# Optimization experiments

Measured on AMD Instinct MI355X. Metric: run time of the kernel, lower is better.

## Reference

```python
import math
import numpy as np
import jax
import jax.numpy as jnp
from jax import lax

D_MODEL = 1024
BATCH = 8
SEQ = 4096
DEPTH = 1

HEAD_DIM = 64
ROPE_THETA = 10000.0
NORM_EPS = 1e-6
NEG_INF = -1e30

DIFF_HEADS = 4
DIFF_V_DIM = 2 * HEAD_DIM
DIFF_WIDTH = DIFF_HEADS * DIFF_V_DIM
Q_BLOCK = 128

NSA_HEADS = 8
NSA_KV_GROUPS = 2
NSA_HEADS_PER_GROUP = NSA_HEADS // NSA_KV_GROUPS
NSA_WIDTH = NSA_HEADS * HEAD_DIM
KV_COLS = NSA_KV_GROUPS * HEAD_DIM
CMP_BLOCK = 32
CMP_STRIDE = 16
CMP_HIDDEN = 4 * HEAD_DIM
SLC_BLOCK = 64
SLC_TOPK = 16
WINDOW = 512
NSA_Q_BLOCK = 64
N_BRANCHES = 3

MIX_WIDTH = DIFF_WIDTH + NSA_WIDTH
IN_COLS = 2 * DIFF_HEADS * 2 * HEAD_DIM + DIFF_WIDTH + NSA_WIDTH + 6 * KV_COLS + NSA_HEADS * N_BRANCHES
D_FF = ((8 * D_MODEL + 3 * 256 - 1) // (3 * 256)) * 256


def rms_norm(x, g):
    xf = x.astype(jnp.float32)
    y = xf * lax.rsqrt(jnp.mean(xf * xf, axis=-1, keepdims=True) + NORM_EPS)
    return (y * g.astype(jnp.float32)).astype(x.dtype)


def rope_tables(S):
    inv = 1.0 / (ROPE_THETA ** (jnp.arange(0, HEAD_DIM, 2, dtype=jnp.float32) / HEAD_DIM))
    ang = jnp.arange(S, dtype=jnp.float32)[:, None] * inv[None, :]
    return jnp.cos(ang), jnp.sin(ang)


def apply_rope(x, cos, sin):
    x1, x2 = jnp.split(x, 2, axis=-1)
    c = cos.astype(x.dtype)
    s = sin.astype(x.dtype)
    return jnp.concatenate([x1 * c - x2 * s, x1 * s + x2 * c], axis=-1)


def masked_softmax(s, mask):
    p = jax.nn.softmax(jnp.where(mask, s, NEG_INF), axis=-1)
    return jnp.where(mask, p, 0.0)


def diff_attention(q, k, v, lam):
    B, H, _, S, d = q.shape
    scale = d ** -0.5
    kpos = jnp.arange(S)

    def block(i):
        s0 = i * Q_BLOCK
        qb = lax.dynamic_slice_in_dim(q, s0, Q_BLOCK, axis=3)
        s = jnp.einsum('bhmqd,bhmkd->bhmqk', qb, k).astype(jnp.float32) * scale
        qpos = s0 + jnp.arange(Q_BLOCK)
        mask = kpos[None, :] <= qpos[:, None]
        p = jax.nn.softmax(jnp.where(mask, s, NEG_INF), axis=-1)
        a = p[:, :, 0] - lam * p[:, :, 1]
        return jnp.einsum('bhqk,bhke->bhqe', a.astype(v.dtype), v)

    o = lax.map(block, jnp.arange(S // Q_BLOCK))
    return o.transpose(1, 0, 3, 2, 4).reshape(B, S, H, v.shape[-1])


def compress_tokens(t, tok_idx, pos, w1, w2):
    blocks = t[:, :, tok_idx] + pos.astype(t.dtype)
    flat = blocks.reshape(blocks.shape[0], blocks.shape[1], blocks.shape[2], -1)
    return jax.nn.silu(flat @ w1) @ w2


def selection_overlap(n_cmp, n_sel):
    c0 = np.arange(n_cmp)[:, None] * CMP_STRIDE
    s0 = np.arange(n_sel)[None, :] * SLC_BLOCK
    ov = np.clip(np.minimum(c0 + CMP_BLOCK, s0 + SLC_BLOCK) - np.maximum(c0, s0), 0, None)
    return (ov / CMP_BLOCK).astype(np.float32)


def nsa_attention(q, kc_tok, vc_tok, ks, vs, kw, vw, gates,
                  k_pos, k_w1, k_w2, v_pos, v_w1, v_w2):
    B, G, Hg, S, d = q.shape
    dt = q.dtype
    scale = d ** -0.5
    QB = NSA_Q_BLOCK
    n_cmp = (S - CMP_BLOCK) // CMP_STRIDE + 1
    n_sel = S // SLC_BLOCK
    top_n = min(SLC_TOPK, n_sel)

    tok_idx = np.arange(n_cmp)[:, None] * CMP_STRIDE + np.arange(CMP_BLOCK)[None, :]
    kc = compress_tokens(kc_tok, tok_idx, k_pos, k_w1, k_w2)
    vc = compress_tokens(vc_tok, tok_idx, v_pos, v_w1, v_w2)
    cmp_end = jnp.asarray(tok_idx[:, -1])
    overlap = jnp.asarray(selection_overlap(n_cmp, n_sel))

    ks_blk = ks.reshape(B, G, n_sel, SLC_BLOCK, d)
    vs_blk = vs.reshape(B, G, n_sel, SLC_BLOCK, d)
    kw_pad = jnp.pad(kw, ((0, 0), (0, 0), (WINDOW, 0), (0, 0)))
    vw_pad = jnp.pad(vw, ((0, 0), (0, 0), (WINDOW, 0), (0, 0)))
    gather_blocks = jax.vmap(jax.vmap(lambda t, i: t[i]))
    blk = jnp.arange(n_sel)

    def block(i):
        s0 = i * QB
        qb = lax.dynamic_slice_in_dim(q, s0, QB, axis=3)
        gb = lax.dynamic_slice_in_dim(gates, s0, QB, axis=3)
        qpos = s0 + jnp.arange(QB)

        sc = jnp.einsum('bghqd,bgnd->bghqn', qb, kc).astype(jnp.float32) * scale
        pc = masked_softmax(sc, cmp_end[None, :] <= qpos[:, None])
        o_cmp = jnp.einsum('bghqn,bgnd->bghqd', pc.astype(dt), vc)

        imp = jnp.einsum('bghqn,nj->bgqj', pc, overlap)
        cur = qpos // SLC_BLOCK
        valid = blk[None, :] * SLC_BLOCK <= qpos[:, None]
        forced = (blk[None, :] == 0) | (blk[None, :] == cur[:, None]) | (blk[None, :] == cur[:, None] - 1)
        imp = jnp.where(forced, jnp.inf, jnp.where(valid, imp, -jnp.inf))
        _, sel = lax.top_k(imp, top_n)
        kg = gather_blocks(ks_blk, sel)
        vg = gather_blocks(vs_blk, sel)
        tpos = sel[..., None] * SLC_BLOCK + jnp.arange(SLC_BLOCK)
        smask = (tpos <= qpos[:, None, None]).reshape(B, G, 1, QB, top_n * SLC_BLOCK)
        ss = jnp.einsum('bghqd,bgqnld->bghqnl', qb, kg).astype(jnp.float32) * scale
        ps = masked_softmax(ss.reshape(B, G, Hg, QB, top_n * SLC_BLOCK), smask)
        o_slc = jnp.einsum('bghqm,bgqmd->bghqd', ps.astype(dt),
                           vg.reshape(B, G, QB, top_n * SLC_BLOCK, d))

        kwb = lax.dynamic_slice_in_dim(kw_pad, s0, WINDOW + QB, axis=2)
        vwb = lax.dynamic_slice_in_dim(vw_pad, s0, WINDOW + QB, axis=2)
        wpos = s0 - WINDOW + jnp.arange(WINDOW + QB)
        wmask = (wpos[None, :] <= qpos[:, None]) & (wpos[None, :] > qpos[:, None] - WINDOW) & (wpos[None, :] >= 0)
        sw = jnp.einsum('bghqd,bgkd->bghqk', qb, kwb).astype(jnp.float32) * scale
        pw = masked_softmax(sw, wmask)
        o_win = jnp.einsum('bghqk,bgkd->bghqd', pw.astype(dt), vwb)

        return gb[..., 0:1] * o_cmp + gb[..., 1:2] * o_slc + gb[..., 2:3] * o_win

    o = lax.map(block, jnp.arange(S // QB))
    return o.transpose(1, 0, 4, 2, 3, 5).reshape(B, S, G * Hg * d)


def hybrid_mixer(h, layer, w_in, lambda_q1, lambda_k1, lambda_q2, lambda_k2, diff_subln,
                 k_cmp_pos, k_cmp_w1, k_cmp_w2, v_cmp_pos, v_cmp_w1, v_cmp_w2, w_out):
    B, S, _ = h.shape
    cos, sin = rope_tables(S)
    proj = h @ w_in
    sizes = [DIFF_HEADS * 2 * HEAD_DIM, DIFF_HEADS * 2 * HEAD_DIM, DIFF_WIDTH, NSA_WIDTH,
             KV_COLS, KV_COLS, KV_COLS, KV_COLS, KV_COLS, KV_COLS, NSA_HEADS * N_BRANCHES]
    dq, dk, dv, nq, kc, vc, ks, vs, kw, vw, gt = jnp.split(
        proj, np.cumsum(sizes)[:-1].tolist(), axis=-1)

    dq = apply_rope(dq.reshape(B, S, DIFF_HEADS, 2, HEAD_DIM).transpose(0, 2, 3, 1, 4), cos, sin)
    dk = apply_rope(dk.reshape(B, S, DIFF_HEADS, 2, HEAD_DIM).transpose(0, 2, 3, 1, 4), cos, sin)
    dv = dv.reshape(B, S, DIFF_HEADS, DIFF_V_DIM).transpose(0, 2, 1, 3)
    lam_init = 0.8 - 0.6 * math.exp(-0.3 * layer)
    f32 = jnp.float32
    lam = (jnp.exp(jnp.sum(lambda_q1.astype(f32) * lambda_k1.astype(f32)))
           - jnp.exp(jnp.sum(lambda_q2.astype(f32) * lambda_k2.astype(f32))) + lam_init)
    o_diff = diff_attention(dq, dk, dv, lam)
    o_diff = (rms_norm(o_diff, diff_subln) * (1.0 - lam_init)).reshape(B, S, DIFF_WIDTH)

    def q_heads(t):
        return t.reshape(B, S, NSA_KV_GROUPS, NSA_HEADS_PER_GROUP, HEAD_DIM).transpose(0, 2, 3, 1, 4)

    def kv_heads(t):
        return t.reshape(B, S, NSA_KV_GROUPS, HEAD_DIM).transpose(0, 2, 1, 3)

    nq = apply_rope(q_heads(nq), cos, sin)
    kc = apply_rope(kv_heads(kc), cos, sin)
    ks = apply_rope(kv_heads(ks), cos, sin)
    kw = apply_rope(kv_heads(kw), cos, sin)
    gates = jax.nn.sigmoid(gt.reshape(B, S, NSA_KV_GROUPS, NSA_HEADS_PER_GROUP, N_BRANCHES)
                           .transpose(0, 2, 3, 1, 4))
    o_nsa = nsa_attention(nq, kc, kv_heads(vc), ks, kv_heads(vs), kw, kv_heads(vw), gates,
                          k_cmp_pos, k_cmp_w1, k_cmp_w2, v_cmp_pos, v_cmp_w1, v_cmp_w2)

    return jnp.concatenate([o_diff, o_nsa], axis=-1) @ w_out


def setup_inputs(seed: int = 0) -> dict:
    key = jax.random.key(seed)
    k = jax.random.split(key, 24)
    L = DEPTH

    def nrm(kk, shape, scale):
        return jax.random.normal(kk, shape, jnp.float32) * scale

    def gain(kk, n):
        return 1.0 + 0.05 * jax.random.normal(kk, (L, n), jnp.float32)

    cmp_in = CMP_BLOCK * HEAD_DIM
    return {
        'x': nrm(k[0], (BATCH, SEQ, D_MODEL), 1.0),
        'attn_pre_norm': gain(k[1], D_MODEL),
        'w_in': nrm(k[2], (L, D_MODEL, IN_COLS), D_MODEL ** -0.5),
        'lambda_q1': nrm(k[3], (L, HEAD_DIM), 0.1),
        'lambda_k1': nrm(k[4], (L, HEAD_DIM), 0.1),
        'lambda_q2': nrm(k[5], (L, HEAD_DIM), 0.1),
        'lambda_k2': nrm(k[6], (L, HEAD_DIM), 0.1),
        'diff_subln': gain(k[7], DIFF_V_DIM),
        'k_cmp_pos': nrm(k[8], (L, CMP_BLOCK, HEAD_DIM), 0.1),
        'k_cmp_w1': nrm(k[9], (L, cmp_in, CMP_HIDDEN), cmp_in ** -0.5),
        'k_cmp_w2': nrm(k[10], (L, CMP_HIDDEN, HEAD_DIM), CMP_HIDDEN ** -0.5),
        'v_cmp_pos': nrm(k[11], (L, CMP_BLOCK, HEAD_DIM), 0.1),
        'v_cmp_w1': nrm(k[12], (L, cmp_in, CMP_HIDDEN), cmp_in ** -0.5),
        'v_cmp_w2': nrm(k[13], (L, CMP_HIDDEN, HEAD_DIM), CMP_HIDDEN ** -0.5),
        'w_out': nrm(k[14], (L, MIX_WIDTH, D_MODEL), MIX_WIDTH ** -0.5),
        'attn_post_norm': gain(k[15], D_MODEL),
        'ffn_pre_norm': gain(k[16], D_MODEL),
        'w_gate': nrm(k[17], (L, D_MODEL, D_FF), D_MODEL ** -0.5),
        'w_up': nrm(k[18], (L, D_MODEL, D_FF), D_MODEL ** -0.5),
        'w_down': nrm(k[19], (L, D_FF, D_MODEL), D_FF ** -0.5),
        'ffn_post_norm': gain(k[20], D_MODEL),
    }


def reference(x, attn_pre_norm, w_in, lambda_q1, lambda_k1, lambda_q2, lambda_k2, diff_subln,
              k_cmp_pos, k_cmp_w1, k_cmp_w2, v_cmp_pos, v_cmp_w1, v_cmp_w2, w_out,
              attn_post_norm, ffn_pre_norm, w_gate, w_up, w_down, ffn_post_norm):
    for l in range(DEPTH):
        h = rms_norm(x, attn_pre_norm[l])
        mix = hybrid_mixer(h, l, w_in[l], lambda_q1[l], lambda_k1[l], lambda_q2[l], lambda_k2[l],
                           diff_subln[l], k_cmp_pos[l], k_cmp_w1[l], k_cmp_w2[l],
                           v_cmp_pos[l], v_cmp_w1[l], v_cmp_w2[l], w_out[l])
        x = x + rms_norm(mix, attn_post_norm[l])
        h = rms_norm(x, ffn_pre_norm[l])
        f = (jax.nn.silu(h @ w_gate[l]) * (h @ w_up[l])) @ w_down[l]
        x = x + rms_norm(f, ffn_post_norm[l])
    return x
```

## Files before the change

kernel.hip:

```cpp
#include <hip/hip_runtime.h>
#include <hip/hip_cooperative_groups.h>
#include <cstdio>
#include <cstdint>
namespace cg = cooperative_groups;

#ifndef MULTI_LAUNCH
#define MULTI_LAUNCH 0
#endif
#ifndef PROBE_MODE
#define PROBE_MODE 0
#endif

typedef unsigned short bf16_t;
typedef short bf16x8 __attribute__((ext_vector_type(8)));
typedef short s16x4 __attribute__((ext_vector_type(4)));
typedef float f32x16 __attribute__((ext_vector_type(16)));
typedef float f32x4 __attribute__((ext_vector_type(4)));
typedef float f32x2 __attribute__((ext_vector_type(2)));
typedef unsigned u32x4 __attribute__((ext_vector_type(4)));
typedef unsigned u32x2 __attribute__((ext_vector_type(2)));
typedef __bf16 bf16v2 __attribute__((ext_vector_type(2)));
typedef unsigned long long u64;

#define DI __device__ __forceinline__
// ... 723 lines not shown
        __syncthreads();
        const float* b1 = (const float*)(p.ws + OFF_B1) + kv * 256 + nt * 128;
        bf16_t* HID = (bf16_t*)(p.ws + OFF_HID) + (size_t)(kv * 16 + bg) * 65536 + (size_t)mt * 128 * 256 + nt * 128;
        const float* C0 = (const float*)lds; const float* C1 = (const float*)(lds + HALF_LDS);
#pragma unroll 1
        for (int c = threadIdx.x; c < 2048; c += 512) {
            const int a = c >> 4, ch = c & 15;
            float v[8], v2[8], bb[8]; ld8(C0 + a * CP + ch * 8, v); ld8(C1 + a * CP + ch * 8, v2); ld8(b1 + ch * 8, bb);
#pragma unroll
            for (int e = 0; e < 8; ++e) { const float z = (v[e] + v2[e]) + bb[e]; v[e] = z * sigmoidf(z); }
            *(u32x4*)(HID + (size_t)a * 256 + ch * 8) = pk8(v);
        }
        __syncthreads();
    }
}
DI void phase3(const Params& p, unsigned char* lds) {
    unsigned char* hl = lds + VHALF * HALF_LDS;
    for (int t = blockIdx.x; t < 64; t += gridDim.x) {
        const int kv = t >> 5, bg = (t >> 1) & 15, mt = t & 1, kh = VHALF * 128;
        const bf16_t* A = (const bf16_t*)(p.ws + OFF_HID) + (size_t)(kv * 16 + bg) * 65536 + (size_t)mt * 128 * 256 + kh;
        const bf16_t* B = (const bf16_t*)(p.ws + OFF_W2T) + (size_t)kv * 128 * 256 + kh;
        f32x16 acc[2][2]; zero_acc(acc);
        if (kv == 0) { gemm_main<false>(A, 256, B, 256, 128, acc, hl); acc_to_lds<false>(acc, hl); }
        else { gemm_main<true>(A, 256, B, 256, 128, acc, hl); acc_to_lds<true>(acc, hl); }
        __syncthreads();
        const float* C0 = (const float*)lds; const float* C1 = (const float*)(lds + HALF_LDS);
        if (kv == 0) {
            bf16_t* KC = (bf16_t*)(p.ws + OFF_KCMP) + (size_t)bg * 256 * 64 + (size_t)mt * 128 * 64;
#pragma unroll 1
            for (int c = threadIdx.x; c < 128 * 8; c += 512) {
                const int a = c >> 3, ch = c & 7;
                float v[8], v2[8]; ld8(C0 + a * CP + ch * 8, v); ld8(C1 + a * CP + ch * 8, v2);
#pragma unroll
                for (int e = 0; e < 8; ++e) v[e] += v2[e];
                *(u32x4*)(KC + (size_t)a * 64 + ch * 8) = pk8(v);
            }
        } else {
            bf16_t* VC = (bf16_t*)(p.ws + OFF_VCMPT) + (size_t)bg * 64 * 256;
#pragma unroll 1
            for (int c = threadIdx.x; c < 64 * 16; c += 512) {
                const int a = c >> 4, ch = c & 15;
                const int n = mt * 128 + ch * 8;
                float v[8], v2[8]; ld8(C0 + a * CP + ch * 8, v); ld8(C1 + a * CP + ch * 8, v2);
#pragma unroll
                for (int e = 0; e < 8; ++e) v[e] += v2[e];
                *(u32x4*)(VC + ((size_t)(n >> 6) * 64 + a) * 64 + (n & 63)) = pk8(v);
            }
        }
        __syncthreads();
    }
}

constexpr int KP = 144;
constexpr int VP = 144;
constexpr int KT_BYTES = 64 * KP;
constexpr float SM_C = 0.125f * 1.4426950408889634f;
#define NEG_INF (-__builtin_inff())

template <int DV> struct KVStage { u32x4 k[1]; u32x4 v[DV / 64]; };

template <int DV, bool HAS_V>
DI void kv_gload(KVStage<DV>& st, const bf16_t* __restrict__ Kb, const bf16_t* __restrict__ VTb, int ldv, int key0) {
    const int tid = threadIdx.x;
    st.k[0] = *(const u32x4*)(Kb + (size_t)(key0 + (tid >> 3)) * 64 + (tid & 7) * 8);
    if (HAS_V) {
#pragma unroll
        for (int i = 0; i < DV / 64; ++i) { const int c = tid + 512 * i; st.v[i] = *(const u32x4*)(VTb + (size_t)(key0 >> 6) * (DV * 64) + c * 8); }
    }
}
template <int DV, bool HAS_V>
DI void kv_sstore(const KVStage<DV>& st, unsigned char* buf) {
    const int tid = threadIdx.x;
    *(u32x4*)(buf + (tid >> 3) * KP + (tid & 7) * 16) = st.k[0];
    if (HAS_V) {
#pragma unroll
        for (int i = 0; i < DV / 64; ++i) {
            const int c = tid + 512 * i, kc = c & 7; unsigned char* q = buf + KT_BYTES + (c >> 3) * VP + (kc >> 1) * 32 + (kc & 1) * 8;
            u32x2 lo, hi; lo.x = st.v[i].x; lo.y = st.v[i].y; hi.x = st.v[i].z; hi.y = st.v[i].w;
            *(u32x2*)q = lo; *(u32x2*)(q + 16) = hi;
        }
    }
}
template <int DV, bool HAS_V, class Next, class Body>
DI void kv_loop(unsigned char* lds, const bf16_t* Kb, const bf16_t* VTb, int ldv, int nt, int j0, Next next, Body body, int probe = 0, const KVStage<DV>* pre = nullptr) {
    constexpr int SB = KT_BYTES + (HAS_V ? DV * VP : 0);
    KVStage<DV> st;
    int jn = j0;
    if (pre) { st = *pre; kv_sstore<DV, HAS_V>(st, lds); }
    else if (probe != 1) { kv_gload<DV, HAS_V>(st, Kb, VTb, ldv, jn * 64); kv_sstore<DV, HAS_V>(st, lds); }
    __syncthreads();
    for (int i = 0; i < nt; ++i) {
        const int j = jn;
        const bool more = (i + 1 < nt);
        if (more) { jn = next(j); if (probe != 1) kv_gload<DV, HAS_V>(st, Kb, VTb, ldv, jn * 64); }
        if (probe != 2) body(j, (const unsigned char*)(lds + (i & 1) * SB));
        if (more && probe != 1) kv_sstore<DV, HAS_V>(st, lds + ((i + 1) & 1) * SB);
        __syncthreads();
    }
}
DI void attn_scores(const unsigned char* kb, const bf16x8 (&qf)[4], int r, int h, f32x16& s0, f32x16& s1) {
#pragma unroll
    for (int i = 0; i < 16; ++i) { s0[i] = 0.f; s1[i] = 0.f; }
#pragma unroll
    for (int s = 0; s < 4; ++s) {
        const bf16x8 k0 = *(const bf16x8*)(kb + r * KP + s * 32 + h * 16);
        const bf16x8 k1 = *(const bf16x8*)(kb + (32 + r) * KP + s * 32 + h * 16);
        s0 = MFMA(k0, qf[s], s0); s1 = MFMA(k1, qf[s], s1);
    }
}
DI void pack_p(const f32x16& p0, const f32x16& p1, bf16x8 (&pf)[2][2]) {
#pragma unroll
    for (int sp = 0; sp < 2; ++sp) {
        u32x4 a, b;
        a.x = pk_bf16(p0[8 * sp + 0], p0[8 * sp + 1]); a.y = pk_bf16(p0[8 * sp + 2], p0[8 * sp + 3]);
        a.z = pk_bf16(p0[8 * sp + 4], p0[8 * sp + 5]); a.w = pk_bf16(p0[8 * sp + 6], p0[8 * sp + 7]);
        b.x = pk_bf16(p1[8 * sp + 0], p1[8 * sp + 1]); b.y = pk_bf16(p1[8 * sp + 2], p1[8 * sp + 3]);
        b.z = pk_bf16(p1[8 * sp + 4], p1[8 * sp + 5]); b.w = pk_bf16(p1[8 * sp + 6], p1[8 * sp + 7]);
        pf[0][sp] = __builtin_bit_cast(bf16x8, a); pf[1][sp] = __builtin_bit_cast(bf16x8, b);
    }
}
template <int DV>
DI void attn_pv(const unsigned char* vb, const bf16x8 (&pf)[2][2], int r, int h, f32x16 (&o)[DV / 32]) {
#pragma unroll
    for (int dt = 0; dt < DV / 32; ++dt)
#pragma unroll
        for (int mt = 0; mt < 2; ++mt)
#pragma unroll
            for (int sp = 0; sp < 2; ++sp) {
                const bf16x8 vf = *(const bf16x8*)(vb + (dt * 32 + r) * VP + (2 * mt + sp) * 32 + h * 16);
                o[dt] = MFMA(vf, pf[mt][sp], o[dt]);
            }
}
constexpr float SM_THR = 7.2f;
typedef float f32x8 __attribute__((ext_vector_type(8)));
DI float hsum16(const f32x16& v) {
    const f32x8 a = __builtin_shufflevector(v, v, 0, 1, 2, 3, 4, 5, 6, 7) + __builtin_shufflevector(v, v, 8, 9, 10, 11, 12, 13, 14, 15);
    const f32x4 b = __builtin_shufflevector(a, a, 0, 1, 2, 3) + __builtin_shufflevector(a, a, 4, 5, 6, 7);
    return (b[0] + b[1]) + (b[2] + b[3]);
}
template <int DV>
DI void attn_softmax_pv(f32x16& s0, f32x16& s1, float& m, float& l, f32x16 (&o)[DV / 32], const unsigned char* vb, int r, int h) {
    s0 = s0 * SM_C; s1 = s1 * SM_C;
    const f32x16 t = __builtin_elementwise_max(s0, s1);
    float mx = fmaxf(fmaxf(fmaxf(t[0], t[1]), fmaxf(t[2], t[3])), fmaxf(fmaxf(t[4], t[5]), fmaxf(t[6], t[7])));
    mx = fmaxf(mx, fmaxf(fmaxf(fmaxf(t[8], t[9]), fmaxf(t[10], t[11])), fmaxf(fmaxf(t[12], t[13]), fmaxf(t[14], t[15]))));
    mx = xhalf_max(mx);
    if (!__all(mx - m <= SM_THR)) {
        const float mn = fmaxf(m, mx);
        const float alpha = fast_exp2(m - mn);
        l *= alpha; m = mn;
#pragma unroll
        for (int dt = 0; dt < DV / 32; ++dt) o[dt] = o[dt] * alpha;
    }
    s0 = s0 - m; s1 = s1 - m;
#pragma unroll
    for (int i = 0; i < 16; ++i) { s0[i] = fast_exp2(s0[i]); s1[i] = fast_exp2(s1[i]); }
    const f32x16 sm = s0 + s1;
    l += xhalf_sum(hsum16(sm));
    bf16x8 pf[2][2]; pack_p(s0, s1, pf);
    attn_pv<DV>(vb, pf, r, h, o);
}

DI void diff_unit(const Params& p, int u, unsigned char* lds, int probe = 0) {
    int tid_ = threadIdx.x; asm volatile("" : "+v"(tid_));
    const int lane = tid_ & 63, w = tid_ >> 6, r = lane & 31, h = lane >> 5;
    const int qt = 15 - (u >> 5), bh = u & 31, b = bh >> 2, hh = bh & 3;
    const int q0 = qt * 256, wq0 = q0 + 32 * w, qpos = wq0 + r;
    const int ntl = 4 * qt + 4;
    const float lam = ((const float*)(p.ws + OFF_CTL))[16];
    const bf16_t* VTb = (const bf16_t*)(p.ws + OFF_VDT) + (size_t)(b * 4 + hh) * 128 * 4096;
#pragma unroll 1
    for (int mp = 0; mp < 2; ++mp) {
// ... 83 lines not shown
DI void nsa_unit(const Params& p, int u, unsigned char* lds, int probe = 0) {
    int tid_ = threadIdx.x; asm volatile("" : "+v"(tid_));
    const int lane = tid_ & 63, w = tid_ >> 6, r = lane & 31, h = lane >> 5;
    const int qt = 63 - (u >> 4), bg = u & 15, b = bg >> 1, g = bg & 1;
    const int hq = w >> 2, q0 = qt * 64, qb = q0 + 32 * hq, qpos = qb + r, head = g * 4 + (w & 3);
    float* IMPW = (float*)(lds + NSA_IMPW);
    u64* SEL = (u64*)(lds + NSA_SEL);
    u64* UN = (u64*)(lds + NSA_UN);
    const bf16_t* Qb = (const bf16_t*)(p.ws + OFF_QN) + ((size_t)(b * 8 + head) * 4096) * 64;
    bf16x8 qf[4];
#pragma unroll
    for (int s = 0; s < 4; ++s) qf[s] = *(const bf16x8*)(Qb + (size_t)qpos * 64 + s * 16 + h * 8);
#pragma unroll
    for (int s = 0; s < 4; ++s) asm volatile("" : "+v"(qf[s]));
    const float* gp = (const float*)(p.ws + OFF_GATES) + ((size_t)b * 4096 + qpos) * 24 + head * 3;
    auto inc = [](int j) { return j + 1; };
    f32x16 oacc[2];

    float* FT = (float*)(lds + NSA_FT);
    {
        const bf16_t* Kc = (const bf16_t*)(p.ws + OFF_KCMP) + (size_t)bg * 256 * 64;
        const bf16_t* VcT = (const bf16_t*)(p.ws + OFF_VCMPT) + (size_t)bg * 64 * 256;
        const int nmax = ((q0 + 32) >> 4) + 1, ntc = (nmax + 63) >> 6;
        const int nvalid = qpos >= 31 ? ((qpos - 31) >> 4) + 1 : 0;
        float m = -1e30f, l = 0.f, carry = 0.f;
        f32x16 oc[2];
#pragma unroll
        for (int dt = 0; dt < 2; ++dt)
#pragma unroll
            for (int i = 0; i < 16; ++i) oc[dt][i] = 0.f;
        kv_loop<64, true>(lds, Kc, VcT, 256, ntc, 0, inc, [&](int j, const unsigned char* sb) {
            f32x16 s0, s1; attn_scores(sb, qf, r, h, s0, s1);
            float mx = NEG_INF;
#pragma unroll
            for (int i = 0; i < 16; ++i) {
                const int n = j * 64 + crow(i, h);
                if (n >= nvalid) s0[i] = NEG_INF;
                if (n + 32 >= nvalid) s1[i] = NEG_INF;
                mx = fmaxf(mx, fmaxf(s0[i], s1[i]));
            }
            mx = xhalf_max(mx);
            const float mn = fmaxf(m, mx);
            const float alpha = fast_exp2((m - mn) * SM_C), nb = -mn * SM_C;
            m = mn; l *= alpha; carry *= alpha;
#pragma unroll
            for (int dt = 0; dt < 2; ++dt) oc[dt] = oc[dt] * alpha;
            if (h == 0) FT[(w * 32 + r) * 4 + j] = mn;
            float rs = 0.f;
#pragma unroll
            for (int i = 0; i < 16; ++i) {
                s0[i] = fast_exp2(__builtin_fmaf(s0[i], SM_C, nb)); s1[i] = fast_exp2(__builtin_fmaf(s1[i], SM_C, nb));
                rs += s0[i] + s1[i];
            }
            l += xhalf_sum(rs);
#pragma unroll
            for (int mt = 0; mt < 2; ++mt)
#pragma unroll
                for (int a = 0; a < 4; ++a) {
                    const float x0 = mt ? s1[4 * a] : s0[4 * a], x1 = mt ? s1[4 * a + 1] : s0[4 * a + 1];
                    const float x2 = mt ? s1[4 * a + 2] : s0[4 * a + 2], x3 = mt ? s1[4 * a + 3] : s0[4 * a + 3];
                    float mainv = ((x0 + x1) + x2) + 0.5f * x3;
                    const float cr = 0.5f * x3;
                    const float other = __shfl_xor(cr, 32);
                    mainv += h ? other : carry;
                    carry = other;
                    IMPW[(w * 32 + r) * 64 + 16 * j + 8 * mt + 2 * a + h] = mainv;
                }
            bf16x8 pf[2][2]; pack_p(s0, s1, pf);
            attn_pv<64>(sb + KT_BYTES, pf, r, h, oc);
        }, probe);
        const float invl = l > 0.f ? 1.f / l : 0.f;
        if (h == 0) {
#pragma unroll
            for (int t = 0; t < 4; ++t)
                if (t < ntc) { const float mt_ = FT[(w * 32 + r) * 4 + t]; FT[(w * 32 + r) * 4 + t] = fast_exp2((mt_ - m) * SM_C) * invl; }
        }
        const float g0 = gp[0] * invl;
#pragma unroll
        for (int dt = 0; dt < 2; ++dt)
#pragma unroll
            for (int i = 0; i < 16; ++i) oacc[dt][i] = g0 * oc[dt][i];
        __syncthreads();
    }
    KVStage<64> preS; kv_gload<64, true>(preS, (const bf16_t*)(p.ws + OFF_KS) + (size_t)bg * 4096 * 64, (const bf16_t*)(p.ws + OFF_VST) + (size_t)bg * 64 * 4096, 0, 0);
    {
        u64 un = 0;
#pragma unroll 1
        for (int qq = 0; qq < 8; ++qq) {
            const int rr = 8 * w + qq, qp = q0 + rr, cur = qp >> 6, j = lane;
            const bool valid = j <= cur;
            float v = 0.f;
            if (valid) {
                const float* ip = IMPW + ((rr >> 5) * 4 * 32 + (rr & 31)) * 64 + j;
                const float* fp = FT + ((rr >> 5) * 4 * 32 + (rr & 31)) * 4 + (j >> 4);
                v = ((ip[0] * fp[0] + ip[2048] * fp[128]) + ip[4096] * fp[256]) + ip[6144] * fp[384];
            }
            const bool forced = (j == 0) || (j == cur) || (j == cur - 1);
            const float key = forced ? __builtin_inff() : (valid ? v : NEG_INF);
            const unsigned kb_ = __float_as_uint(key);
            const unsigned uk = (kb_ & 0x80000000u) ? ~kb_ : (kb_ | 0x80000000u);
            unsigned thr = 0u;
#pragma unroll
            for (int bit = 31; bit >= 0; --bit) {
                const unsigned cand = thr | (1u << bit);
                if (__popcll(__ballot(uk >= cand)) >= 16) thr = cand;
            }
            const u64 gtm = __ballot(uk > thr), eqm = __ballot(uk == thr);
            const int need = 16 - (int)__popcll(gtm);
            const int below = (int)__builtin_amdgcn_mbcnt_hi((unsigned)(eqm >> 32), __builtin_amdgcn_mbcnt_lo((unsigned)eqm, 0u));
            const bool sel = ((uk > thr) || (uk == thr && below < need)) && valid;
            const u64 mask = __ballot(sel);
            if (lane == 0) SEL[rr] = mask;
            un |= mask;
        }
        if (lane == 0) UN[w] = un;
        __syncthreads();
    }
    const u64 mysel = SEL[32 * hq + r];
    const u64 U = ((UN[0] | UN[1]) | (UN[2] | UN[3])) | ((UN[4] | UN[5]) | (UN[6] | UN[7]));
    unsigned char* ql = lds + NSA_IMPW + (w * 32 + r) * 144 + h * 16;
#pragma unroll
    for (int s = 0; s < 4; ++s) *(bf16x8*)(ql + s * 32) = qf[s];
    {
        const bf16_t* Ks = (const bf16_t*)(p.ws + OFF_KS) + (size_t)bg * 4096 * 64;
        const bf16_t* VsT = (const bf16_t*)(p.ws + OFF_VST) + (size_t)bg * 64 * 4096;
        const int nts = __popcll(U), j0 = __ffsll((long long)U) - 1;
        f32x16 o[2];
#pragma unroll
        for (int dt = 0; dt < 2; ++dt)
#pragma unroll
            for (int i = 0; i < 16; ++i) o[dt][i] = 0.f;
        float m = -1e30f, l = 0.f;
        kv_loop<64, true>(lds, Ks, VsT, 4096, nts, j0, [U](int j) { return __ffsll((long long)(U & (~0ull << (j + 1)))) - 1; }, [&](int j, const unsigned char* sb) {
            const bool mine = (mysel >> j) & 1ull;
            if (__ballot(mine) != 0ull) {
                bf16x8 q2[4];
#pragma unroll
                for (int s = 0; s < 4; ++s) q2[s] = *(const bf16x8*)(ql + s * 32);
                f32x16 s0, s1; attn_scores(sb, q2, r, h, s0, s1);
                const int lim = mine ? (qpos - 64 * j) : -1;
#pragma unroll
                for (int i = 0; i < 16; ++i) {
                    const int kl = crow(i, h);
                    if (kl > lim) s0[i] = NEG_INF;
                    if (kl + 32 > lim) s1[i] = NEG_INF;
                }
                attn_softmax_pv<64>(s0, s1, m, l, o, sb + KT_BYTES, r, h);
            }
        }, probe, &preS);
        const float sc = l > 0.f ? gp[1] / l : 0.f;
#pragma unroll
        for (int dt = 0; dt < 2; ++dt)
#pragma unroll
            for (int i = 0; i < 16; ++i) oacc[dt][i] += sc * o[dt][i];
    }
    {
        const bf16_t* Kw = (const bf16_t*)(p.ws + OFF_KW) + (size_t)bg * 4096 * 64;
        const bf16_t* VwT = (const bf16_t*)(p.ws + OFF_VWT) + (size_t)bg * 64 * 4096;
        const int tlo = (q0 > 511 ? q0 - 511 : 0) >> 6, thi = (q0 + 63) >> 6;
        f32x16 o[2];
#pragma unroll
        for (int dt = 0; dt < 2; ++dt)
#pragma unroll
            for (int i = 0; i < 16; ++i) o[dt][i] = 0.f;
        float m = -1e30f, l = 0.f;
        kv_loop<64, true>(lds, Kw, VwT, 4096, thi - tlo + 1, tlo, inc, [&](int j, const unsigned char* sb) {
            const int k0 = j * 64;
            if (k0 > qb + 31 || k0 + 63 <= qb - 512) return;
            bf16x8 q2[4];
#pragma unroll
            for (int s = 0; s < 4; ++s) q2[s] = *(const bf16x8*)(ql + s * 32);
            f32x16 s0, s1; attn_scores(sb, q2, r, h, s0, s1);
            if (!(k0 + 63 <= qb && k0 > qb + 31 - 512)) {
#pragma unroll
                for (int i = 0; i < 16; ++i) {
                    const int ka = k0 + crow(i, h), kb2 = ka + 32;
                    if (!(ka <= qpos && ka > qpos - 512)) s0[i] = NEG_INF;
                    if (!(kb2 <= qpos && kb2 > qpos - 512)) s1[i] = NEG_INF;
                }
            }
            attn_softmax_pv<64>(s0, s1, m, l, o, sb + KT_BYTES, r, h);
        }, probe);
        const float sc = l > 0.f ? gp[2] / l : 0.f;
#pragma unroll
        for (int dt = 0; dt < 2; ++dt)
#pragma unroll
            for (int i = 0; i < 16; ++i) oacc[dt][i] += sc * o[dt][i];
    }
    if (probe) {
        float chk = 0.f;
#pragma unroll
        for (int dt = 0; dt < 2; ++dt)
#pragma unroll
            for (int i = 0; i < 16; ++i) chk += oacc[dt][i];
        if (chk == 1.2345e-30f) ((float*)(p.ws + OFF_CTL))[33] = chk;
        return;
    }
    bf16_t* O = (bf16_t*)(p.ws + OFF_O) + ((size_t)b * 4096 + qpos) * 1024 + 512 + head * 64;
#pragma unroll
    for (int dt = 0; dt < 2; ++dt)
#pragma unroll
        for (int g4 = 0; g4 < 4; ++g4) {
            u32x2 ov; ov.x = pk_bf16(oacc[dt][4 * g4], oacc[dt][4 * g4 + 1]); ov.y = pk_bf16(oacc[dt][4 * g4 + 2], oacc[dt][4 * g4 + 3]);
            *(u32x2*)(O + dt * 32 + 8 * g4 + 4 * h) = ov;
        }
}
DI void phase4(const Params& p, unsigned char* lds, int rep = 0, int probe = 0, int which = 3) {
    unsigned* counter = (unsigned*)(p.ws + OFF_CTL) + 2 * rep;
    volatile int* su = (volatile int*)(lds + LDS_UNIT);
    if (which & 1) for (;;) {
        if (threadIdx.x == 0) *su = (int)atomicAdd(counter, 1u);
        __syncthreads();
        const int u = *su;
        __syncthreads();
        if (u >= 512) break;
        diff_unit(p, u, lds, probe);
    }
    if (which & 2) for (;;) {
        if (threadIdx.x == 0) *su = (int)atomicAdd(counter + 1, 1u);
        __syncthreads();
        const int u = *su;
        __syncthreads();
        if (u >= 1024) break;
        nsa_unit(p, u, lds, probe);
    }
}
DI void phase5(const Params& p, unsigned char* lds) {
    pg8::Gemm g; g.A = (const bf16_t*)(p.ws + OFF_O); g.Bt = (const bf16_t*)(p.ws + OFF_WOUTT); g.M = T; g.N = 1024; g.K = 1024;
    pg8::StaticOrder S; S.init(T, 1024, (int)gridDim.x, (int)blockIdx.x);
    pg8::EpiPlain E; E.O = (bf16_t*)(p.ws + OFF_MIX); E.ldc = 1024;
    pg8::gemm_phase<pg8::EpiPlain, pg8::StaticOrder, true, true>((PG8_LAS unsigned char*)lds, g, S, E);
    __syncthreads();
}
DI void phase6(const Params& p) {
    const int lane = VTID & 63, w = VTID >> 6;
    const float* x = p.in[0]; const float* gpost = p.in[15]; const float* gffn = p.in[16];
    const bf16_t* MIX = (const bf16_t*)(p.ws + OFF_MIX);
    bf16_t* H = (bf16_t*)(p.ws + OFF_H);
    float* RSTD = (float*)(p.ws + OFF_GATES);
    const int stride = VGRID * 4;
    int row = VBLK * 4 + w;
    u32x2 um[4], nu[4]; f32x4 xv[4], nx[4];
    if (row < T) {
#pragma unroll
        for (int i = 0; i < 4; ++i) { um[i] = *(const u32x2*)(MIX + (size_t)row * 1024 + i * 256 + lane * 4); xv[i] = *(const f32x4*)(x + (size_t)row * 1024 + i * 256 + lane * 4); }
    }
    for (; row < T; row += stride) {
        const int nrow = row + stride;
        if (nrow < T) {
#pragma unroll
            for (int i = 0; i < 4; ++i) { nu[i] = *(const u32x2*)(MIX + (size_t)nrow * 1024 + i * 256 + lane * 4); nx[i] = *(const f32x4*)(x + (size_t)nrow * 1024 + i * 256 + lane * 4); }
        }
        f32x4 mv[4]; float ss = 0.f;
#pragma unroll
        for (int i = 0; i < 4; ++i) {
            mv[i][0] = bflo(um[i].x); mv[i][1] = bfhi(um[i].x); mv[i][2] = bflo(um[i].y); mv[i][3] = bfhi(um[i].y);
            ss += mv[i][0] * mv[i][0] + mv[i][1] * mv[i][1] + mv[i][2] * mv[i][2] + mv[i][3] * mv[i][3];
        }
        ss = wave_sum(ss);
        const float rstd = rsqrtf(ss * (1.f / 1024.f) + NORM_EPS);
        if (lane == 0) RSTD[row] = rstd;
        float ss2 = 0.f;
#pragma unroll
        for (int i = 0; i < 4; ++i) {
            const f32x4 gg = *(const f32x4*)(gpost + i * 256 + lane * 4);
#pragma unroll
            for (int e2 = 0; e2 < 4; ++e2) { xv[i][e2] += mv[i][e2] * rstd * gg[e2]; ss2 += xv[i][e2] * xv[i][e2]; }
        }
        ss2 = wave_sum(ss2);
        const float rstd2 = rsqrtf(ss2 * (1.f / 1024.f) + NORM_EPS);
#pragma unroll
        for (int i = 0; i < 4; ++i) {
            const f32x4 gg = *(const f32x4*)(gffn + i * 256 + lane * 4);
            u32x2 o; o.x = pk_bf16(xv[i][0] * rstd2 * gg[0], xv[i][1] * rstd2 * gg[1]); o.y = pk_bf16(xv[i][2] * rstd2 * gg[2], xv[i][3] * rstd2 * gg[3]);
            *(u32x2*)(H + (size_t)row * 1024 + i * 256 + lane * 4) = o;
        }
#pragma unroll
        for (int i = 0; i < 4; ++i) { um[i] = nu[i]; xv[i] = nx[i]; }
    }
}
DI void phase7(const Params& p, unsigned char* lds, int probe = 0) {
    pg8::Gemm g; g.A = (const bf16_t*)(p.ws + OFF_H); g.Bt = (const bf16_t*)(p.ws + OFF_WGUT); g.M = T; g.N = 2 * DFF; g.K = 1024;
    pg8::StaticOrder S; S.init(T, 2 * DFF, (int)gridDim.x, (int)blockIdx.x);
    pg8::EpiSwiGLU E; E.ACT = (bf16_t*)(p.ws + OFF_ACT); E.ldc = DFF;
    pg8::gemm_phase<pg8::EpiSwiGLU, pg8::StaticOrder, true, true>((PG8_LAS unsigned char*)lds, g, S, E);
    __syncthreads();
}
DI void phase8(const Params& p, unsigned char* lds) {
    pg8::Gemm g; g.A = (const bf16_t*)(p.ws + OFF_ACT); g.Bt = (const bf16_t*)(p.ws + OFF_WDT); g.M = T; g.N = 1024; g.K = DFF;
    pg8::StaticOrder S; S.init(T, 1024, (int)gridDim.x, (int)blockIdx.x);
    pg8::EpiPlain E; E.O = (bf16_t*)(p.ws + OFF_O); E.ldc = 1024;
    pg8::gemm_phase<pg8::EpiPlain, pg8::StaticOrder, true, true>((PG8_LAS unsigned char*)lds, g, S, E);
    __syncthreads();
}
DI void phase9(const Params& p) {
    const int lane = VTID & 63, w = VTID >> 6;
    const float* x = p.in[0]; const float* g1 = p.in[15]; const float* g2 = p.in[20];
    const bf16_t* MIX = (const bf16_t*)(p.ws + OFF_MIX);
    const bf16_t* F = (const bf16_t*)(p.ws + OFF_O);
    const float* RSTD = (const float*)(p.ws + OFF_GATES);
    const int stride = VGRID * 4;
    int row = VBLK * 4 + w;
    u32x2 uf[4], um[4], nf[4], nm[4]; f32x4 xr[4], nx[4]; float r1 = 0.f, nr1 = 0.f;
    if (row < T) {
#pragma unroll
        for (int i = 0; i < 4; ++i) {
            uf[i] = *(const u32x2*)(F + (size_t)row * 1024 + i * 256 + lane * 4); um[i] = *(const u32x2*)(MIX + (size_t)row * 1024 + i * 256 + lane * 4);
            xr[i] = *(const f32x4*)(x + (size_t)row * 1024 + i * 256 + lane * 4);
        }
        r1 = RSTD[row];
    }
    for (; row < T; row += stride) {
        const int nrow = row + stride;
        if (nrow < T) {
#pragma unroll
            for (int i = 0; i < 4; ++i) {
                nf[i] = *(const u32x2*)(F + (size_t)nrow * 1024 + i * 256 + lane * 4); nm[i] = *(const u32x2*)(MIX + (size_t)nrow * 1024 + i * 256 + lane * 4);
                nx[i] = *(const f32x4*)(x + (size_t)nrow * 1024 + i * 256 + lane * 4);
            }
            nr1 = RSTD[nrow];
        }
        f32x4 fv[4], mv[4]; float ss = 0.f;
#pragma unroll
        for (int i = 0; i < 4; ++i) {
            fv[i][0] = bflo(uf[i].x); fv[i][1] = bfhi(uf[i].x); fv[i][2] = bflo(uf[i].y); fv[i][3] = bfhi(uf[i].y);
            mv[i][0] = bflo(um[i].x); mv[i][1] = bfhi(um[i].x); mv[i][2] = bflo(um[i].y); mv[i][3] = bfhi(um[i].y);
            ss += fv[i][0] * fv[i][0] + fv[i][1] * fv[i][1] + fv[i][2] * fv[i][2] + fv[i][3] * fv[i][3];
        }
        ss = wave_sum(ss);
        const float rstd = rsqrtf(ss * (1.f / 1024.f) + NORM_EPS);
#pragma unroll
        for (int i = 0; i < 4; ++i) {
            const f32x4 ga = *(const f32x4*)(g1 + i * 256 + lane * 4);
            const f32x4 gb = *(const f32x4*)(g2 + i * 256 + lane * 4);
            f32x4 xv = xr[i];
#pragma unroll
            for (int e2 = 0; e2 < 4; ++e2) { xv[e2] += mv[i][e2] * r1 * ga[e2]; xv[e2] += fv[i][e2] * rstd * gb[e2]; }
            *(f32x4*)(p.out + (size_t)row * 1024 + i * 256 + lane * 4) = xv;
        }
#pragma unroll
        for (int i = 0; i < 4; ++i) { uf[i] = nf[i]; um[i] = nm[i]; xr[i] = nx[i]; }
        r1 = nr1;
    }
}

__global__ void __launch_bounds__(512, 2) mega(Params p) {
    extern __shared__ __attribute__((aligned(16))) unsigned char lds[];
    cg::grid_group grid = cg::this_grid();
    const bool fused = (p.ph_hi - p.ph_lo) > 1;
    XcdBarrier xb; xb.bar = (unsigned*)(p.ws + OFF_XB); xb.x = 0; xb.st = (volatile LAS unsigned*)(lds + LDS_XB);
    if (fused) {
        if (threadIdx.x == 0) { xb.st[0] = 0u; xb.st[1] = 0u; }
        __syncthreads();
        xb = xcd_barrier_post((unsigned*)(p.ws + OFF_XB), (volatile LAS unsigned*)(lds + LDS_XB));
    }
    if (p.ph_hi > 1000) grid.sync();
#ifndef ONLY_PH
#define ONLY_PH -1
#endif
#define PH_ON(n) (ONLY_PH < 0 || ONLY_PH == (n))
#define RUN_PHASE(n, call) if (p.ph_lo <= (n) && (n) < p.ph_hi) { if (PH_ON(n)) { call; } if ((n) + 1 < p.ph_hi) { xcd_barrier(xb); if (PROBE_MODE == 1) xcd_barrier(xb); } }
    RUN_PHASE(0, phase0(p, lds))
    RUN_PHASE(1, phase1(p, lds))
    RUN_PHASE(2, phase2(p, lds))
    RUN_PHASE(3, phase3(p, lds))
    RUN_PHASE(4, phase4(p, lds))
#if PROBE_MODE == 2
    RUN_PHASE(4, phase4(p, lds, 1))
#endif
#if PROBE_MODE == 8
    RUN_PHASE(4, phase4(p, lds, 1, 0, 1))
#endif
#if PROBE_MODE == 9
    RUN_PHASE(4, phase4(p, lds, 1, 0, 2))
#endif
#if PROBE_MODE == 6
    RUN_PHASE(4, phase4(p, lds, 1, 1))
#endif
#if PROBE_MODE == 7
    RUN_PHASE(4, phase4(p, lds, 1, 2))
#endif
    RUN_PHASE(5, phase5(p, lds))
    RUN_PHASE(6, phase6(p))
    RUN_PHASE(7, phase7(p, lds))
#if PROBE_MODE == 3
    RUN_PHASE(7, phase7(p, lds))
#endif
#if PROBE_MODE == 4
    RUN_PHASE(7, phase7(p, lds, 1))
#endif
#if PROBE_MODE == 5
    RUN_PHASE(7, phase7(p, lds, 2))
#endif
    RUN_PHASE(8, phase8(p, lds))
    RUN_PHASE(9, phase9(p))
}

extern "C" void kernel_launch(void* const* d_in, const int* in_sizes, int n_in, void* d_out, int out_size, void* d_ws, size_t ws_size, hipStream_t stream) {
    static int grid_blocks = 0;
    if (grid_blocks == 0) {
        if (n_in != 21 || ws_size < WS_END) { fprintf(stderr, "kernel_launch: unexpected n_in %d / ws %zu (need %zu)\n", n_in, ws_size, (size_t)WS_END); grid_blocks = -1; return; }
        int dev = 0, cus = 0, per_cu = 0;
        hipGetDevice(&dev);
        hipDeviceGetAttribute(&cus, hipDeviceAttributeMultiprocessorCount, dev);
        if (hipFuncSetAttribute((const void*)mega, hipFuncAttributeMaxDynamicSharedMemorySize, LDS_BYTES) != hipSuccess) { fprintf(stderr, "kernel_launch: hipFuncSetAttribute failed\n"); grid_blocks = -1; return; }
        hipOccupancyMaxActiveBlocksPerMultiprocessor(&per_cu, (const void*)mega, 512, LDS_BYTES);
        if (per_cu < 1) per_cu = 1;
        if (per_cu > 1) per_cu = 1;
        grid_blocks = cus * per_cu;
        if (grid_blocks > 256) grid_blocks = 256;
    }
    if (grid_blocks < 0) return;
    Params p{};
    for (int i = 0; i < 21; ++i) p.in[i] = (const float*)d_in[i];
    p.out = (float*)d_out; p.ws = (unsigned char*)d_ws;
#if MULTI_LAUNCH
    for (int ph = 0; ph < NPH; ++ph) {
        p.ph_lo = ph; p.ph_hi = ph + 1;
        hipLaunchKernelGGL(mega, dim3(grid_blocks), dim3(512), LDS_BYTES, stream, p);
    }
#else
    p.ph_lo = 0; p.ph_hi = NPH;
    if (hipMemsetAsync((unsigned char*)d_ws + OFF_XB, 0, XCD_BAR_WORDS * 4, stream) != hipSuccess) { fprintf(stderr, "kernel_launch: memset of barrier words failed\n"); return; }
    void* args[] = {&p};
    hipError_t e = hipLaunchCooperativeKernel((const void*)mega, dim3(grid_blocks), dim3(512), args, LDS_BYTES, stream);
// ... 4 lines not shown
```

Before: 1.650 ms.

## Interleave top-k radix threshold searches across rows; drop manual prefetch in norm phases

The per-row 32-step ballot threshold search for top-k block selection now runs for all 8 rows of a wave at once, with the bit loop outside, so independent ballots can overlap. The early global prefetch of the first selected KV tile before the selection step is removed, and the KV loop always loads its first tile itself. The software-pipelined next-row prefetches in the two residual/RMSNorm elementwise phases are replaced by plain per-row loads. This cuts register pressure and serial ballot latency, but gives up some overlap of memory loads with compute.

New measurement: 1.638 ms. No clear change (-0.7%).

```diff
diff --git a/kernel.hip b/kernel.hip
--- a/kernel.hip
+++ b/kernel.hip
@@ -829,12 +829,11 @@
     }
 }
 template <int DV, bool HAS_V, class Next, class Body>
-DI void kv_loop(unsigned char* lds, const bf16_t* Kb, const bf16_t* VTb, int ldv, int nt, int j0, Next next, Body body, int probe = 0, const KVStage<DV>* pre = nullptr) {
+DI void kv_loop(unsigned char* lds, const bf16_t* Kb, const bf16_t* VTb, int ldv, int nt, int j0, Next next, Body body, int probe = 0) {
     constexpr int SB = KT_BYTES + (HAS_V ? DV * VP : 0);
     KVStage<DV> st;
     int jn = j0;
-    if (pre) { st = *pre; kv_sstore<DV, HAS_V>(st, lds); }
-    else if (probe != 1) { kv_gload<DV, HAS_V>(st, Kb, VTb, ldv, jn * 64); kv_sstore<DV, HAS_V>(st, lds); }
+    if (probe != 1) { kv_gload<DV, HAS_V>(st, Kb, VTb, ldv, jn * 64); kv_sstore<DV, HAS_V>(st, lds); }
     __syncthreads();
     for (int i = 0; i < nt; ++i) {
         const int j = jn;
@@ -1084,12 +1083,12 @@
             for (int i = 0; i < 16; ++i) oacc[dt][i] = g0 * oc[dt][i];
         __syncthreads();
     }
-    KVStage<64> preS; kv_gload<64, true>(preS, (const bf16_t*)(p.ws + OFF_KS) + (size_t)bg * 4096 * 64, (const bf16_t*)(p.ws + OFF_VST) + (size_t)bg * 64 * 4096, 0, 0);
     {
-        u64 un = 0;
-#pragma unroll 1
+        unsigned uk8[8]; bool val8[8];
+        const int j = lane;
+#pragma unroll
         for (int qq = 0; qq < 8; ++qq) {
-            const int rr = 8 * w + qq, qp = q0 + rr, cur = qp >> 6, j = lane;
+            const int rr = 8 * w + qq, qp = q0 + rr, cur = qp >> 6;
             const bool valid = j <= cur;
             float v = 0.f;
             if (valid) {
@@ -1100,19 +1099,30 @@
             const bool forced = (j == 0) || (j == cur) || (j == cur - 1);
             const float key = forced ? __builtin_inff() : (valid ? v : NEG_INF);
             const unsigned kb_ = __float_as_uint(key);
-            const unsigned uk = (kb_ & 0x80000000u) ? ~kb_ : (kb_ | 0x80000000u);
-            unsigned thr = 0u;
-#pragma unroll
-            for (int bit = 31; bit >= 0; --bit) {
-                const unsigned cand = thr | (1u << bit);
-                if (__popcll(__ballot(uk >= cand)) >= 16) thr = cand;
-            }
+            uk8[qq] = (kb_ & 0x80000000u) ? ~kb_ : (kb_ | 0x80000000u);
+            val8[qq] = valid;
+        }
+        unsigned thr8[8];
+#pragma unroll
+        for (int qq = 0; qq < 8; ++qq) thr8[qq] = 0u;
+#pragma unroll
+        for (int bit = 31; bit >= 0; --bit) {
+#pragma unroll
+            for (int qq = 0; qq < 8; ++qq) {
+                const unsigned cand = thr8[qq] | (1u << bit);
+                if (__popcll(__ballot(uk8[qq] >= cand)) >= 16) thr8[qq] = cand;
+            }
+        }
+        u64 un = 0;
+#pragma unroll
+        for (int qq = 0; qq < 8; ++qq) {
+            const unsigned uk = uk8[qq], thr = thr8[qq];
             const u64 gtm = __ballot(uk > thr), eqm = __ballot(uk == thr);
             const int need = 16 - (int)__popcll(gtm);
             const int below = (int)__builtin_amdgcn_mbcnt_hi((unsigned)(eqm >> 32), __builtin_amdgcn_mbcnt_lo((unsigned)eqm, 0u));
-            const bool sel = ((uk > thr) || (uk == thr && below < need)) && valid;
+            const bool sel = ((uk > thr) || (uk == thr && below < need)) && val8[qq];
             const u64 mask = __ballot(sel);
-            if (lane == 0) SEL[rr] = mask;
+            if (lane == 0) SEL[8 * w + qq] = mask;
             un |= mask;
         }
         if (lane == 0) UN[w] = un;
@@ -1149,7 +1159,7 @@
                 }
                 attn_softmax_pv<64>(s0, s1, m, l, o, sb + KT_BYTES, r, h);
             }
-        }, probe, &preS);
+        }, probe);
         const float sc = l > 0.f ? gp[1] / l : 0.f;
 #pragma unroll
         for (int dt = 0; dt < 2; ++dt)
@@ -1240,23 +1250,13 @@
     const bf16_t* MIX = (const bf16_t*)(p.ws + OFF_MIX);
     bf16_t* H = (bf16_t*)(p.ws + OFF_H);
     float* RSTD = (float*)(p.ws + OFF_GATES);
-    const int stride = VGRID * 4;
-    int row = VBLK * 4 + w;
-    u32x2 um[4], nu[4]; f32x4 xv[4], nx[4];
-    if (row < T) {
-#pragma unroll
-        for (int i = 0; i < 4; ++i) { um[i] = *(const u32x2*)(MIX + (size_t)row * 1024 + i * 256 + lane * 4); xv[i] = *(const f32x4*)(x + (size_t)row * 1024 + i * 256 + lane * 4); }
-    }
-    for (; row < T; row += stride) {
-        const int nrow = row + stride;
-        if (nrow < T) {
-#pragma unroll
-            for (int i = 0; i < 4; ++i) { nu[i] = *(const u32x2*)(MIX + (size_t)nrow * 1024 + i * 256 + lane * 4); nx[i] = *(const f32x4*)(x + (size_t)nrow * 1024 + i * 256 + lane * 4); }
-        }
-        f32x4 mv[4]; float ss = 0.f;
+    for (int row = VBLK * 4 + w; row < T; row += VGRID * 4) {
+        f32x4 mv[4], xv[4]; float ss = 0.f;
 #pragma unroll
         for (int i = 0; i < 4; ++i) {
-            mv[i][0] = bflo(um[i].x); mv[i][1] = bfhi(um[i].x); mv[i][2] = bflo(um[i].y); mv[i][3] = bfhi(um[i].y);
+            const u32x2 u = *(const u32x2*)(MIX + (size_t)row * 1024 + i * 256 + lane * 4);
+            mv[i][0] = bflo(u.x); mv[i][1] = bfhi(u.x); mv[i][2] = bflo(u.y); mv[i][3] = bfhi(u.y);
+            xv[i] = *(const f32x4*)(x + (size_t)row * 1024 + i * 256 + lane * 4);
             ss += mv[i][0] * mv[i][0] + mv[i][1] * mv[i][1] + mv[i][2] * mv[i][2] + mv[i][3] * mv[i][3];
         }
         ss = wave_sum(ss);
@@ -1267,7 +1267,7 @@
         for (int i = 0; i < 4; ++i) {
             const f32x4 gg = *(const f32x4*)(gpost + i * 256 + lane * 4);
 #pragma unroll
-            for (int e2 = 0; e2 < 4; ++e2) { xv[i][e2] += mv[i][e2] * rstd * gg[e2]; ss2 += xv[i][e2] * xv[i][e2]; }
+            for (int e = 0; e < 4; ++e) { xv[i][e] += mv[i][e] * rstd * gg[e]; ss2 += xv[i][e] * xv[i][e]; }
         }
         ss2 = wave_sum(ss2);
         const float rstd2 = rsqrtf(ss2 * (1.f / 1024.f) + NORM_EPS);
@@ -1277,8 +1277,6 @@
             u32x2 o; o.x = pk_bf16(xv[i][0] * rstd2 * gg[0], xv[i][1] * rstd2 * gg[1]); o.y = pk_bf16(xv[i][2] * rstd2 * gg[2], xv[i][3] * rstd2 * gg[3]);
             *(u32x2*)(H + (size_t)row * 1024 + i * 256 + lane * 4) = o;
         }
-#pragma unroll
-        for (int i = 0; i < 4; ++i) { um[i] = nu[i]; xv[i] = nx[i]; }
     }
 }
 DI void phase7(const Params& p, unsigned char* lds, int probe = 0) {
@@ -1301,48 +1299,28 @@
     const bf16_t* MIX = (const bf16_t*)(p.ws + OFF_MIX);
     const bf16_t* F = (const bf16_t*)(p.ws + OFF_O);
     const float* RSTD = (const float*)(p.ws + OFF_GATES);
-    const int stride = VGRID * 4;
-    int row = VBLK * 4 + w;
-    u32x2 uf[4], um[4], nf[4], nm[4]; f32x4 xr[4], nx[4]; float r1 = 0.f, nr1 = 0.f;
-    if (row < T) {
+    for (int row = VBLK * 4 + w; row < T; row += VGRID * 4) {
+        f32x4 fv[4], mv[4]; float ss = 0.f;
 #pragma unroll
         for (int i = 0; i < 4; ++i) {
-            uf[i] = *(const u32x2*)(F + (size_t)row * 1024 + i * 256 + lane * 4); um[i] = *(const u32x2*)(MIX + (size_t)row * 1024 + i * 256 + lane * 4);
-            xr[i] = *(const f32x4*)(x + (size_t)row * 1024 + i * 256 + lane * 4);
-        }
-        r1 = RSTD[row];
-    }
-    for (; row < T; row += stride) {
-        const int nrow = row + stride;
-        if (nrow < T) {
-#pragma unroll
-            for (int i = 0; i < 4; ++i) {
-                nf[i] = *(const u32x2*)(F + (size_t)nrow * 1024 + i * 256 + lane * 4); nm[i] = *(const u32x2*)(MIX + (size_t)nrow * 1024 + i * 256 + lane * 4);
-                nx[i] = *(const f32x4*)(x + (size_t)nrow * 1024 + i * 256 + lane * 4);
-            }
-            nr1 = RSTD[nrow];
-        }
-        f32x4 fv[4], mv[4]; float ss = 0.f;
-#pragma unroll
-        for (int i = 0; i < 4; ++i) {
-            fv[i][0] = bflo(uf[i].x); fv[i][1] = bfhi(uf[i].x); fv[i][2] = bflo(uf[i].y); fv[i][3] = bfhi(uf[i].y);
-            mv[i][0] = bflo(um[i].x); mv[i][1] = bfhi(um[i].x); mv[i][2] = bflo(um[i].y); mv[i][3] = bfhi(um[i].y);
+            const u32x2 u = *(const u32x2*)(F + (size_t)row * 1024 + i * 256 + lane * 4);
+            fv[i][0] = bflo(u.x); fv[i][1] = bfhi(u.x); fv[i][2] = bflo(u.y); fv[i][3] = bfhi(u.y);
+            const u32x2 um = *(const u32x2*)(MIX + (size_t)row * 1024 + i * 256 + lane * 4);
+            mv[i][0] = bflo(um.x); mv[i][1] = bfhi(um.x); mv[i][2] = bflo(um.y); mv[i][3] = bfhi(um.y);
             ss += fv[i][0] * fv[i][0] + fv[i][1] * fv[i][1] + fv[i][2] * fv[i][2] + fv[i][3] * fv[i][3];
         }
         ss = wave_sum(ss);
         const float rstd = rsqrtf(ss * (1.f / 1024.f) + NORM_EPS);
+        const float rstd1 = RSTD[row];
 #pragma unroll
         for (int i = 0; i < 4; ++i) {
             const f32x4 ga = *(const f32x4*)(g1 + i * 256 + lane * 4);
             const f32x4 gb = *(const f32x4*)(g2 + i * 256 + lane * 4);
-            f32x4 xv = xr[i];
-#pragma unroll
-            for (int e2 = 0; e2 < 4; ++e2) { xv[e2] += mv[i][e2] * r1 * ga[e2]; xv[e2] += fv[i][e2] * rstd * gb[e2]; }
+            f32x4 xv = *(const f32x4*)(x + (size_t)row * 1024 + i * 256 + lane * 4);
+#pragma unroll
+            for (int e = 0; e < 4; ++e) { xv[e] += mv[i][e] * rstd1 * ga[e]; xv[e] += fv[i][e] * rstd * gb[e]; }
             *(f32x4*)(p.out + (size_t)row * 1024 + i * 256 + lane * 4) = xv;
         }
-#pragma unroll
-        for (int i = 0; i < 4; ++i) { uf[i] = nf[i]; um[i] = nm[i]; xr[i] = nx[i]; }
-        r1 = nr1;
     }
 }
 
```
